# Performance work log

Measured on AMD Instinct MI355X. Metric: run time of the kernel, lower is better.

Reference implementation:

```python
"""Hybrid bidirectional encoder trunk with parallel head groups (Hymba-style integration).

Each layer: x -> RMSNorm -> ONE combined input projection whose columns are partitioned into
  group A: windowed grouped-query attention (|i-j| <= 128, per-head learned sink logit, rotary on full head dim)
  group B: multi-head latent attention (low-rank q / kv compression, decoupled shared rotary key)
The two group outputs are concatenated and passed through ONE output projection, then added to the residual.
Then RMSNorm -> dense SwiGLU FFN -> residual add. One final RMSNorm.
Two request batches share all parameters:
  x_prompt (BATCH, SEQ, D_MODEL) -> y_prompt (BATCH, SEQ, D_MODEL)
  x_sample (DEC_BATCH, DEC_SEQ, D_MODEL) -> y_sample (DEC_BATCH, DEC_SEQ, D_MODEL)
"""
import math
import jax, jax.numpy as jnp
from jax import lax
import numpy as np

D_MODEL = 1024
BATCH = 4
SEQ = 8192
DEPTH = 1
DEC_BATCH = 4
DEC_SEQ = 4096

EPS = 1e-6
ROPE_THETA = 10000.0
BLOCK = 128
WINDOW = 128
HA = 8
KVA = 2
GA = HA // KVA
DA = 64
HB = 8
Q_RANK = 384
KV_RANK = 256
DN = 64
DR = 32
DV = 64
SPLIT_SIZES = (HA * DA, KVA * DA, KVA * DA, Q_RANK, KV_RANK, DR)
D_IN = sum(SPLIT_SIZES)
D_MIX = HA * DA + HB * DV
D_FF = int(math.ceil(8 * D_MODEL / 3 / 256) * 256)
NEG = -1e30


def rms_norm(x, g):
    xf = x.astype(jnp.float32)
    y = xf * lax.rsqrt(jnp.mean(xf * xf, axis=-1, keepdims=True) + EPS)
    return (y * g.astype(jnp.float32)).astype(x.dtype)


def rope_tables(seq, dim):
    inv = 1.0 / (ROPE_THETA ** (jnp.arange(0, dim, 2, dtype=jnp.float32) / dim))
    ang = jnp.arange(seq, dtype=jnp.float32)[:, None] * inv[None, :]
    return jnp.cos(ang), jnp.sin(ang)


def apply_rope(x, cos, sin):
    xf = x.astype(jnp.float32)
    half = x.shape[-1] // 2
    x1, x2 = xf[..., :half], xf[..., half:]
    c = cos[None, :, None, :]
    s = sin[None, :, None, :]
    return jnp.concatenate([x1 * c - x2 * s, x2 * c + x1 * s], axis=-1).astype(x.dtype)


def window_gqa_sink(q, k, v, sink):
    B, S = q.shape[0], q.shape[1]
    nb = S // BLOCK
    qb = q.reshape(B, nb, BLOCK, KVA, GA, DA)
    pad = ((0, 0), (BLOCK, BLOCK), (0, 0), (0, 0))

    def bands(t):
        tb = jnp.pad(t, pad).reshape(B, nb + 2, BLOCK, KVA, DA)
        return jnp.concatenate([tb[:, :-2], tb[:, 1:-1], tb[:, 2:]], axis=2)

    kb, vb = bands(k), bands(v)
    s = jnp.einsum('bnqkgd,bnskd->bnkgqs', qb, kb).astype(jnp.float32) * (DA ** -0.5)
    blk = jnp.arange(nb)[:, None, None] * BLOCK
    qpos = blk + jnp.arange(BLOCK)[None, :, None]
    kpos = blk - BLOCK + jnp.arange(3 * BLOCK)[None, None, :]
    valid = (jnp.abs(qpos - kpos) <= WINDOW) & (kpos >= 0) & (kpos < S)
    s = jnp.where(valid[None, :, None, None], s, NEG)
    sink_l = sink.astype(jnp.float32).reshape(KVA, GA)[None, None, :, :, None, None]
    m = jnp.maximum(jnp.max(s, axis=-1, keepdims=True), sink_l)
    p = jnp.exp(s - m)
    denom = jnp.sum(p, axis=-1, keepdims=True) + jnp.exp(sink_l - m)
    o = jnp.einsum('bnkgqs,bnskd->bnqkgd', (p / denom).astype(v.dtype), vb)
    return o.reshape(B, S, HA * DA)


def mla(c_q, c_kv, k_rope, cq_g, w_uq, ckv_g, w_ukv, cos_r, sin_r):
    B, S = c_q.shape[0], c_q.shape[1]
    q = (rms_norm(c_q, cq_g) @ w_uq).reshape(B, S, HB, DN + DR)
    q_nope = q[..., :DN]
    q_rope = apply_rope(q[..., DN:], cos_r, sin_r)
    kv = (rms_norm(c_kv, ckv_g) @ w_ukv).reshape(B, S, HB, DN + DV)
    k_nope, v = kv[..., :DN], kv[..., DN:]
    k_r = apply_rope(k_rope[:, :, None, :], cos_r, sin_r)[:, :, 0]
    nb = S // BLOCK
    qn = q_nope.reshape(B, nb, BLOCK, HB, DN).transpose(1, 0, 2, 3, 4)
    qr = q_rope.reshape(B, nb, BLOCK, HB, DR).transpose(1, 0, 2, 3, 4)
    scale = (DN + DR) ** -0.5

    def block(args):
        qn_b, qr_b = args
        s = (jnp.einsum('bqhd,bshd->bhqs', qn_b, k_nope)
             + jnp.einsum('bqhr,bsr->bhqs', qr_b, k_r)).astype(jnp.float32) * scale
        p = jax.nn.softmax(s, axis=-1)
        return jnp.einsum('bhqs,bshd->bqhd', p.astype(v.dtype), v)

    o = lax.map(block, (qn, qr))
    return o.transpose(1, 0, 2, 3, 4).reshape(B, S, HB * DV)


def encoder_layer(x, cos_a, sin_a, cos_r, sin_r, g_mix, w_in, sink, cq_g, w_uq, ckv_g, w_ukv,
                  w_o, g_ffn, w_gate, w_up, w_down):
    B, S = x.shape[0], x.shape[1]
    h = rms_norm(x, g_mix)
    z = h @ w_in
    idx = list(np.cumsum(SPLIT_SIZES)[:-1])
    qa, ka, va, c_q, c_kv, k_rope = jnp.split(z, idx, axis=-1)
    qa = apply_rope(qa.reshape(B, S, HA, DA), cos_a, sin_a)
    ka = apply_rope(ka.reshape(B, S, KVA, DA), cos_a, sin_a)
    va = va.reshape(B, S, KVA, DA)
    o_a = window_gqa_sink(qa, ka, va, sink)
    o_b = mla(c_q, c_kv, k_rope, cq_g, w_uq, ckv_g, w_ukv, cos_r, sin_r)
    x = x + jnp.concatenate([o_a, o_b], axis=-1) @ w_o
    h = rms_norm(x, g_ffn)
    x = x + (jax.nn.silu(h @ w_gate) * (h @ w_up)) @ w_down
    return x


def trunk(x, g_mix, w_in, sink, cq_g, w_uq, ckv_g, w_ukv, w_o, g_ffn, w_gate, w_up, w_down, g_final):
    S = x.shape[1]
    cos_a, sin_a = rope_tables(S, DA)
    cos_r, sin_r = rope_tables(S, DR)
    for l in range(DEPTH):
        x = encoder_layer(x, cos_a, sin_a, cos_r, sin_r, g_mix[l], w_in[l], sink[l], cq_g[l], w_uq[l],
                          ckv_g[l], w_ukv[l], w_o[l], g_ffn[l], w_gate[l], w_up[l], w_down[l])
    return rms_norm(x, g_final)


def setup_inputs(seed: int = 0) -> dict:
    key = jax.random.key(seed)
    ks = jax.random.split(key, 16)
    f32 = jnp.float32

    def nrm(k, shape, scale):
        return jax.random.normal(k, shape, f32) * scale

    def gain(k, n):
        return 1.0 + 0.01 * jax.random.normal(k, (DEPTH, n), f32)

    return {
        "x_prompt": jax.random.normal(ks[0], (BATCH, SEQ, D_MODEL), f32),
        "x_sample": jax.random.normal(ks[1], (DEC_BATCH, DEC_SEQ, D_MODEL), f32),
        "g_mix": gain(ks[2], D_MODEL),
        "w_in": nrm(ks[3], (DEPTH, D_MODEL, D_IN), D_MODEL ** -0.5),
        "sink": nrm(ks[4], (DEPTH, HA), 0.5),
        "cq_g": gain(ks[5], Q_RANK),
        "w_uq": nrm(ks[6], (DEPTH, Q_RANK, HB * (DN + DR)), Q_RANK ** -0.5),
        "ckv_g": gain(ks[7], KV_RANK),
        "w_ukv": nrm(ks[8], (DEPTH, KV_RANK, HB * (DN + DV)), KV_RANK ** -0.5),
        "w_o": nrm(ks[9], (DEPTH, D_MIX, D_MODEL), D_MIX ** -0.5),
        "g_ffn": gain(ks[10], D_MODEL),
        "w_gate": nrm(ks[11], (DEPTH, D_MODEL, D_FF), D_MODEL ** -0.5),
        "w_up": nrm(ks[12], (DEPTH, D_MODEL, D_FF), D_MODEL ** -0.5),
        "w_down": nrm(ks[13], (DEPTH, D_FF, D_MODEL), D_FF ** -0.5),
        "g_final": 1.0 + 0.01 * jax.random.normal(ks[14], (D_MODEL,), f32),
    }


def reference(x_prompt, x_sample, g_mix, w_in, sink, cq_g, w_uq, ckv_g, w_ukv, w_o, g_ffn,
              w_gate, w_up, w_down, g_final):
    y_prompt = trunk(x_prompt, g_mix, w_in, sink, cq_g, w_uq, ckv_g, w_ukv, w_o, g_ffn,
                     w_gate, w_up, w_down, g_final)
    y_sample = trunk(x_sample, g_mix, w_in, sink, cq_g, w_uq, ckv_g, w_ukv, w_o, g_ffn,
                     w_gate, w_up, w_down, g_final)
    return (y_prompt, y_sample)
```

## Files before the change

### kernel.hip

```cpp
#include <hip/hip_runtime.h>
#include <hip/hip_cooperative_groups.h>
#include <cstdio>
#include <cstdint>
namespace cg = cooperative_groups;

typedef unsigned short bf16_t;
typedef short bf16x8 __attribute__((ext_vector_type(8)));
typedef float f32x4 __attribute__((ext_vector_type(4)));
typedef unsigned u32x4 __attribute__((ext_vector_type(4)));
#define LAS __attribute__((address_space(3)))

constexpr int M = 49152, MPROMPT = 32768, DM = 1024;
constexpr int DIN = 1440, DINP = 1536;
constexpr int HA = 8, HB = 8, QRANK = 384, KVRANK = 256, WINDOW = 128;
constexpr int DFF = 2816, NGU = 2 * DFF;
constexpr float EPS = 1e-6f, LOG2E = 1.4426950408889634f;
constexpr float C2A = 0.125f * LOG2E;
constexpr float C2B = 0.10206207261596577f * LOG2E;

constexpr size_t MiB = 1u << 20;
constexpr size_t WS_COSA = 1 * MiB, WS_SINA = 2 * MiB, WS_COSR = 3 * MiB, WS_SINR = 3 * MiB + 512 * 1024;
constexpr size_t WS_RSTD0 = 4 * MiB;
constexpr size_t WS_WIN = 5 * MiB, WS_WUQ = 8 * MiB, WS_WUKV = 9 * MiB, WS_WO = 10 * MiB, WS_WGU = 12 * MiB, WS_WDOWN = 23 * MiB;
constexpr size_t WS_SS = 488 * MiB;
constexpr size_t WS_XB = 32 * MiB, WS_O = 32 * MiB;
constexpr size_t WS_QA = 128 * MiB, WS_KA = 176 * MiB, WS_VA = 188 * MiB, WS_CQ = 200 * MiB, WS_CKV = 236 * MiB;
constexpr size_t WS_QB = 260 * MiB, WS_K96 = 332 * MiB, WS_VB = 404 * MiB;
constexpr size_t WS_H = 128 * MiB, WS_ACT = 224 * MiB, WS_END = 493 * MiB;

__device__ __forceinline__ unsigned pk2(float lo, float hi) {
    typedef float f2 __attribute__((ext_vector_type(2))); typedef __bf16 b2 __attribute__((ext_vector_type(2)));
    f2 v = {lo, hi}; b2 b = __builtin_convertvector(v, b2); return __builtin_bit_cast(unsigned, b);
}
__device__ __forceinline__ float bf2f(unsigned h) { return __uint_as_float(h << 16); }
__device__ __forceinline__ void store8(bf16_t* p, const float* v) {
    u32x4 w; w.x = pk2(v[0], v[1]); w.y = pk2(v[2], v[3]); w.z = pk2(v[4], v[5]); w.w = pk2(v[6], v[7]); *(u32x4*)p = w;
}
__device__ __forceinline__ void row_info(int row, int& t, int& sbase, int& S) {
    if (row < MPROMPT) { S = 8192; t = row & 8191; sbase = row & ~8191; } else { S = 4096; t = row & 4095; sbase = row & ~4095; }
}
__device__ __forceinline__ float wave_sum(float v) {
#pragma unroll
    for (int o = 1; o < 64; o <<= 1) v += __shfl_xor(v, o);
    return v;
}
__device__ __forceinline__ float wave_max(float v) {
#pragma unroll
    for (int o = 1; o < 64; o <<= 1) v = fmaxf(v, __shfl_xor(v, o));
    return v;
}
__device__ __forceinline__ void rope4(float* v, const float* cs, const float* sn) {
    const f32x4 c = *(const f32x4*)cs, s = *(const f32x4*)sn;
#pragma unroll
    for (int i = 0; i < 4; ++i) { const float x1 = v[2 * i], x2 = v[2 * i + 1]; v[2 * i] = x1 * c[i] - x2 * s[i]; v[2 * i + 1] = x2 * c[i] + x1 * s[i]; }
}

__device__ __forceinline__ int map_win(int n) {
    if (n < 640) { const int hb = n & ~63, j = n & 63; return hb + (j >> 1) + 32 * (j & 1); }
    if (n < 1408) return n;
    if (n < 1440) { const int j = n - 1408; return 1408 + (j >> 1) + 16 * (j & 1); }
    return -1;
}
__device__ __forceinline__ int map_wuq(int n) { const int h = n / 96, j = n % 96; if (j < 64) return n; const int jj = j - 64; return h * 96 + 64 + (jj >> 1) + 16 * (jj & 1); }

struct EpiZ {
    const float *rstd0, *cosA, *sinA, *cosR, *sinR; bf16_t *QA, *KA, *VA, *CQ, *CKV, *K96; float* SS;
    __device__ __forceinline__ float rowscale(int row) const { return rstd0[row]; }
    __device__ __forceinline__ void operator()(int row, int c, float* v, float s) const {
        if (c >= DIN) return;
#pragma unroll
        for (int i = 0; i < 8; ++i) v[i] *= s;
        int t, sb, S; row_info(row, t, sb, S);
        if (c < 640) {
            const int j0 = (c & 63) >> 1; rope4(v, cosA + t * 32 + j0, sinA + t * 32 + j0);
            if (c < 512) {
#pragma unroll
                for (int i = 0; i < 8; ++i) v[i] *= C2A;
                store8(QA + (size_t)row * 512 + c, v);
            } else store8(KA + (size_t)row * 128 + (c - 512), v);
        } else if (c < 768) store8(VA + (size_t)row * 128 + (c - 640), v);
        else if (c < 1408) {
            float ss = 0.f;
#pragma unroll
            for (int i = 0; i < 8; ++i) ss += v[i] * v[i];
            ss += __shfl_xor(ss, 16); ss += __shfl_xor(ss, 32);
            if ((c & 31) == 0) SS[(size_t)row * 24 + ((c - 768) >> 5)] = ss;
            if (c < 1152) store8(CQ + (size_t)row * QRANK + (c - 768), v); else store8(CKV + (size_t)row * KVRANK + (c - 1152), v);
        } else {
            const int jc = c - 1408, j0 = jc >> 1; rope4(v, cosR + t * 16 + j0, sinR + t * 16 + j0);
#pragma unroll
            for (int h = 0; h < HB; ++h) store8(K96 + (size_t)row * 768 + h * 96 + 64 + jc, v);
        }
    }
};
struct EpiQ {
    const float *SS, *cosR, *sinR; bf16_t* QB;
    __device__ __forceinline__ float rowscale(int row) const {
        const f32x4* p = (const f32x4*)(SS + (size_t)row * 24); const f32x4 a = p[0], b = p[1], c = p[2];
        const float s = ((a.x + a.y) + (a.z + a.w)) + ((b.x + b.y) + (b.z + b.w)) + ((c.x + c.y) + (c.z + c.w));
        return C2B / sqrtf(s * (1.0f / QRANK) + EPS);
    }
    __device__ __forceinline__ void operator()(int row, int c, float* v, float s) const {
#pragma unroll
        for (int i = 0; i < 8; ++i) v[i] *= s;
        const int j = c % 96;
        if (j >= 64) { int t, sb, S; row_info(row, t, sb, S); const int j0 = (j - 64) >> 1; rope4(v, cosR + t * 16 + j0, sinR + t * 16 + j0); }
        store8(QB + (size_t)row * 768 + c, v);
    }
};
struct EpiKV {
    const float* SS; bf16_t *K96, *VB;
    __device__ __forceinline__ float rowscale(int row) const {
        const f32x4* p = (const f32x4*)(SS + (size_t)row * 24 + 12); const f32x4 a = p[0], b = p[1];
        const float s = ((a.x + a.y) + (a.z + a.w)) + ((b.x + b.y) + (b.z + b.w));
        return 1.0f / sqrtf(s * (1.0f / KVRANK) + EPS);
    }
    __device__ __forceinline__ void operator()(int row, int c, float* v, float s) const {
#pragma unroll
        for (int i = 0; i < 8; ++i) v[i] *= s;
        const int h = c >> 7, j = c & 127;
        if (j < 64) store8(K96 + (size_t)row * 768 + h * 96 + j, v); else store8(VB + (size_t)row * 512 + h * 64 + (j - 64), v);
    }
};
struct EpiRes {
    const float *base_p, *base_s; float* out;
    __device__ __forceinline__ float rowscale(int) const { return 1.f; }
    __device__ __forceinline__ void operator()(int row, int c, float* v, float) const {
        const float* bb = row < MPROMPT ? base_p + (size_t)row * DM : base_s + (size_t)(row - MPROMPT) * DM;
        const f32x4* b = (const f32x4*)(bb + c); f32x4* o = (f32x4*)(out + (size_t)row * DM + c);
        const f32x4 b0 = b[0], b1 = b[1];
        o[0] = (f32x4){v[0] + b0.x, v[1] + b0.y, v[2] + b0.z, v[3] + b0.w}; o[1] = (f32x4){v[4] + b1.x, v[5] + b1.y, v[6] + b1.z, v[7] + b1.w};
    }
};
struct EpiGU {
    bf16_t* ACT;
    __device__ __forceinline__ float rowscale(int) const { return 1.f; }
    __device__ __forceinline__ void operator()(int row, int c, const float* g, const float* u, float) const {
        float a[8];
#pragma unroll
        for (int i = 0; i < 8; ++i) a[i] = g[i] * __builtin_amdgcn_rcpf(1.0f + __builtin_amdgcn_exp2f(-LOG2E * g[i])) * u[i];
        store8(ACT + (size_t)row * DFF + 128 * (c >> 8) + (c & 127), a);
    }
};

namespace pg8 {
#define PG8_LAS __attribute__((address_space(3)))
typedef unsigned short bf16_t;
typedef short bf16x8 __attribute__((ext_vector_type(8)));
typedef float f32x4 __attribute__((ext_vector_type(4)));
typedef unsigned u32x4 __attribute__((ext_vector_type(4)));
constexpr int BM = 256, BK = 64, HALF = 128, HTB = HALF * BK * 2  , STAGE_BYTES = 8 * HTB, NXCD = 8, WGM = 8;

__host__ __device__ __forceinline__ int lds_byte(int r, int c) { const int st = (r >> 4) * 2 + (c >> 5), rr = r & 15, cc = c & 31, ob = rr * 64 + cc * 2; return st * 1024 + (ob ^ (((ob >> 9) & 1) << 5)); }
__host__ __device__ __forceinline__ void stage_rc(int b, int& R, int& C) { const int st = b / 1024, sb = b % 1024, swz = sb ^ (((sb >> 9) & 1) << 5); R = (st >> 1) * 16 + swz / 64; C = (st & 1) * 32 + (swz % 64) / 2; }
__host__ __device__ __forceinline__ int perm32(int rho) { const int n = rho >> 4, i = rho & 15; return 8 * (i >> 2) + 4 * n + (i & 3); }

struct Unit { int pm, pn; };
struct Gemm { const bf16_t* A; const bf16_t* Bt; int M, N, K; };

struct StaticOrder {
    int nM, nN, nwg, G, c;
    __host__ __device__ void init(int M, int N, int G_, int c_) { nM = M / BM; nN = N / BM; nwg = nM * nN; G = G_; c = c_; }
    __host__ __device__ bool next(int i, Unit& u) const {
        const long L = (long)i * G + c; if (L >= nwg) return false;
        int wgid = (int)L; { const int q = nwg / NXCD, r = nwg % NXCD, xcd = wgid % NXCD, off = wgid / NXCD; wgid = (xcd < r ? xcd * (q + 1) : r * (q + 1) + (xcd - r) * q) + off; }
        const int nig = WGM * nN, gid = wgid / nig, fm = gid * WGM, gsz = (nM - fm) < WGM ? (nM - fm) : WGM;
        u.pm = fm + ((wgid % nig) % gsz); u.pn = (wgid % nig) / gsz; return true;
    }
    __device__ __forceinline__ void a_ready(const Unit&) const {}
    __device__ __forceinline__ void done(const Unit&) const {}
};

template <class Epi, class Sched, bool ALIGN_EPI = false, bool SP2 = false>
// ... 222 lines not shown
    for (int r = 1; r < 16; ++r) pmax = fmaxf(pmax, p0[r]);
#pragma unroll
    for (int r = 0; r < 16; ++r) pmax = fmaxf(pmax, p1[r]);
    { auto rr = __builtin_amdgcn_permlane32_swap(__float_as_uint(pmax), __float_as_uint(pmax), false, false); pmax = fmaxf(__uint_as_float(rr[0]), __uint_as_float(rr[1])); }
    float mn;
    if (__builtin_expect(__all(pmax - m_reg <= THR), 1)) { mn = m_reg; alpha = 1.f; }
    else { mn = fmaxf(m_reg, pmax); alpha = __builtin_amdgcn_exp2f(m_reg - mn); m_reg = mn; }
#pragma unroll
    for (int r = 0; r < 16; ++r) p0[r] -= mn;
#pragma unroll
    for (int r = 0; r < 16; ++r) p1[r] -= mn;
#pragma unroll
    for (int r = 0; r < 16; ++r) p0[r] = __builtin_amdgcn_exp2f(p0[r]);
}
__device__ __forceinline__ void finishSM(f32x16& p0, f32x16& p1, float alpha, float& l_reg, bf16x8& pa0, bf16x8& pa1, bf16x8& pa2, bf16x8& pa3) {
#pragma unroll
    for (int r = 0; r < 16; ++r) p1[r] = __builtin_amdgcn_exp2f(p1[r]);
    float ps = 0.f;
#pragma unroll
    for (int r = 0; r < 16; ++r) ps += p0[r];
#pragma unroll
    for (int r = 0; r < 16; ++r) ps += p1[r];
    { auto rr = __builtin_amdgcn_permlane32_swap(__float_as_uint(ps), __float_as_uint(ps), false, false); ps = __uint_as_float(rr[0]) + __uint_as_float(rr[1]); }
    l_reg = l_reg * alpha + ps;
#define ATT_PK4(P, BASE, OUT) do { const unsigned a0 = pk2(P[BASE + 0], P[BASE + 1]), a1 = pk2(P[BASE + 2], P[BASE + 3]), b0 = pk2(P[BASE + 4], P[BASE + 5]), b1 = pk2(P[BASE + 6], P[BASE + 7]); \
        auto r0 = __builtin_amdgcn_permlane32_swap(a0, b0, false, false); auto r1 = __builtin_amdgcn_permlane32_swap(a1, b1, false, false); \
        u32x4 w = {r0[0], r1[0], r0[1], r1[1]}; OUT = __builtin_bit_cast(bf16x8, w); } while (0)
    ATT_PK4(p0, 0, pa0); ATT_PK4(p0, 8, pa1); ATT_PK4(p1, 0, pa2); ATT_PK4(p1, 8, pa3);
#undef ATT_PK4
}
template <int DQK>
__device__ __forceinline__ void qkt(f32x16& p0, f32x16& p1, const LAS unsigned char* Kl, const bf16x8* qr, int r32, int hi) {
    p0 = f32x16{}; p1 = f32x16{};
#pragma unroll
    for (int d0 = 0; d0 < DQK / 16; ++d0) {
        const bf16x8 b0 = *(const LAS bf16x8*)(Kl + (2 * d0 + hi) * KCH + r32 * 16);
        const bf16x8 b1 = *(const LAS bf16x8*)(Kl + (2 * d0 + hi) * KCH + (32 + r32) * 16);
        p0 = __builtin_amdgcn_mfma_f32_32x32x16_bf16(b0, qr[d0], p0, 0, 0, 0);
        p1 = __builtin_amdgcn_mfma_f32_32x32x16_bf16(b1, qr[d0], p1, 0, 0, 0);
    }
}
__device__ __forceinline__ int v_st(int k, int c) { const int kk = (k & ~0xC) | ((k & 4) << 1) | ((k & 8) >> 1); return ((kk >> 3) * 2 + (c >> 5)) * 512 + ((kk & 7) * 32 + (c & 31)) * 2; }
__device__ __forceinline__ int v_rd_base(int lane) { return ((lane & 3) << 3) | (((lane >> 2) & 3) << 6) | (((lane >> 4) & 1) << 5) | (((lane >> 5) & 1) << 8); }
constexpr int v_rd_off(int d0, int ks, int half) { return d0 * 512 + ks * 2048 + half * 1024; }
template <int OFF> __device__ __forceinline__ s16x4 tr_read(int vb) { s16x4 r; asm volatile("ds_read_b64_tr_b16 %0, %1 offset:%2" : "=&v"(r) : "v"(vb), "i"(OFF) : "memory"); return r; }
template <int D0> __device__ __forceinline__ void pv_one(f32x16& od, int vb, bf16x8 pa0, bf16x8 pa1, bf16x8 pa2, bf16x8 pa3) {
    const s16x4 l0 = tr_read<v_rd_off(D0, 0, 0)>(vb), h0 = tr_read<v_rd_off(D0, 0, 1)>(vb), l1 = tr_read<v_rd_off(D0, 1, 0)>(vb), h1 = tr_read<v_rd_off(D0, 1, 1)>(vb);
    const s16x4 l2 = tr_read<v_rd_off(D0, 2, 0)>(vb), h2 = tr_read<v_rd_off(D0, 2, 1)>(vb), l3 = tr_read<v_rd_off(D0, 3, 0)>(vb), h3 = tr_read<v_rd_off(D0, 3, 1)>(vb);
    asm volatile("s_waitcnt lgkmcnt(0)" ::: "memory"); ATT_SBAR();
#define ATT_PK(L, H) (bf16x8){L[0], L[1], L[2], L[3], H[0], H[1], H[2], H[3]}
    od = __builtin_amdgcn_mfma_f32_32x32x16_bf16(pa0, ATT_PK(l0, h0), od, 0, 0, 0);
    od = __builtin_amdgcn_mfma_f32_32x32x16_bf16(pa1, ATT_PK(l1, h1), od, 0, 0, 0);
    od = __builtin_amdgcn_mfma_f32_32x32x16_bf16(pa2, ATT_PK(l2, h2), od, 0, 0, 0);
    od = __builtin_amdgcn_mfma_f32_32x32x16_bf16(pa3, ATT_PK(l3, h3), od, 0, 0, 0);
#undef ATT_PK
}
__device__ __forceinline__ void band_mask(f32x16& p0, f32x16& p1, int dq, int hi) {
#pragma unroll
    for (int r = 0; r < 16; ++r) { const int d0 = dq - crow(r, hi), d1 = d0 - 32;
        if (d0 > WINDOW || d0 < -WINDOW) p0[r] = -1e30f; if (d1 > WINDOW || d1 < -WINDOW) p1[r] = -1e30f; }
}

template <int DQK, bool WIN>
__device__ __forceinline__ void attn_unit(LAS unsigned char* lds, const bf16_t* __restrict__ Qb, int ldq, const bf16_t* __restrict__ Kh, int ldk, const bf16_t* __restrict__ Vh, int ldv,
                                          bf16_t* __restrict__ Ob, int NT, int qk0, float m0, float l0) {
    constexpr int NCH = DQK / 8, NPK = 64 * NCH;
    int tid_ = threadIdx.x; asm volatile("" : "+v"(tid_));
    const int tid = tid_, lane = tid & 63, r32 = lane & 31, hi = lane >> 5; const int wid = __builtin_amdgcn_readfirstlane(tid >> 6);
    LAS unsigned char* K_lds = lds + L_K; LAS unsigned char* V_lds = lds + L_V;
    LAS float* wsf = (LAS float*)(lds + L_WS) + wid * 64;
    float m_reg = m0, l_reg = l0; f32x16 o[2] = {}; bf16x8 qr[DQK / 16];
    const bf16_t* Qw = Qb + (size_t)(wid * 32 + r32) * ldq + hi * 8;
#pragma unroll
    for (int d0 = 0; d0 < DQK / 16; ++d0) qr[d0] = *(const bf16x8*)(Qw + d0 * 16);
    const int kk0 = tid / NCH, kc0 = tid % NCH, kk1 = (512 + tid) / NCH, kc1 = (512 + tid) % NCH;
    const bool two = (NPK > 512) && (tid < NPK - 512);
    const int kst0 = kc0 * KCH + kk0 * 16, kst1 = kc1 * KCH + kk1 * 16;
    const int vk = tid >> 3, vc = (tid & 7) * 8, vst = v_st(vk, vc);
    const int vb0 = (int)(uintptr_t)(V_lds) + v_rd_base(lane);
    struct { bf16x8 k0, k1, v; } sr_[2];
#define ATT_SLOAD(i, kb) do { sr_[i].k0 = *(const bf16x8*)(Kh + (size_t)((kb) + kk0) * ldk + kc0 * 8); if (two) sr_[i].k1 = *(const bf16x8*)(Kh + (size_t)((kb) + kk1) * ldk + kc1 * 8); \
        sr_[i].v = *(const bf16x8*)(Vh + (size_t)((kb) + vk) * ldv + vc); } while (0)
#define ATT_SWRITE(b, i) do { *(LAS bf16x8*)(K_lds + (b) * KBUF + kst0) = sr_[i].k0; if (two) *(LAS bf16x8*)(K_lds + (b) * KBUF + kst1) = sr_[i].k1; \
        *(LAS bf16x8*)(V_lds + (b) * VBUF + vst) = sr_[i].v; } while (0)
#define ATT_RESC(a) do { if (__any((a) < 1.f)) { if (hi == 0) wsf[r32] = (a); asm volatile("s_waitcnt lgkmcnt(0)" ::: "memory"); \
        _Pragma("unroll") for (int d = 0; d < 2; ++d) _Pragma("unroll") for (int r = 0; r < 16; ++r) o[d][r] *= wsf[crow(r, hi)]; } } while (0)
#define ATT_MASK(P0, P1, t) do { if (WIN) band_mask(P0, P1, qk0 + wid * 32 + r32 - (t) * 64, hi); } while (0)
    f32x16 pA0, pA1, pB0, pB1; float alA, alB; bf16x8 pa0, pa1, pa2, pa3;
    ATT_SLOAD(0, 0); asm volatile("s_waitcnt vmcnt(0)" ::: "memory"); ATT_SWRITE(0, 0); __syncthreads();
    qkt<DQK>(pA0, pA1, K_lds, qr, r32, hi); ATT_MASK(pA0, pA1, 0); partialSM(pA0, pA1, m_reg, alA);
    ATT_SLOAD(1, 64); if (2 < NT) ATT_SLOAD(0, 128);
    ATT_SWRITE(1, 1); __syncthreads();
    for (int j = 1; j + 1 < NT; j += 2) {
        ATT_SBAR(); qkt<DQK>(pB0, pB1, K_lds + KBUF, qr, r32, hi); ATT_MASK(pB0, pB1, j);
        finishSM(pA0, pA1, alA, l_reg, pa0, pa1, pa2, pa3); ATT_SBAR();
        ATT_SLOAD(1, (j + 2) * 64); ATT_SBAR();
        pv_one<0>(o[0], vb0, pa0, pa1, pa2, pa3); pv_one<1>(o[1], vb0, pa0, pa1, pa2, pa3); partialSM(pB0, pB1, m_reg, alB);
        __syncthreads(); ATT_SWRITE(0, 0);
        ATT_RESC(alB); __syncthreads();
        ATT_SBAR(); qkt<DQK>(pA0, pA1, K_lds, qr, r32, hi); ATT_MASK(pA0, pA1, j + 1);
        finishSM(pB0, pB1, alB, l_reg, pa0, pa1, pa2, pa3); ATT_SBAR();
        if (j + 3 < NT) ATT_SLOAD(0, (j + 3) * 64); ATT_SBAR();
        pv_one<0>(o[0], vb0 + VBUF, pa0, pa1, pa2, pa3); pv_one<1>(o[1], vb0 + VBUF, pa0, pa1, pa2, pa3); partialSM(pA0, pA1, m_reg, alA);
        __syncthreads(); ATT_SWRITE(1, 1);
        ATT_RESC(alA); __syncthreads();
    }
    ATT_SBAR(); qkt<DQK>(pB0, pB1, K_lds + KBUF, qr, r32, hi); ATT_MASK(pB0, pB1, NT - 1);
    finishSM(pA0, pA1, alA, l_reg, pa0, pa1, pa2, pa3); ATT_SBAR();
    pv_one<0>(o[0], vb0, pa0, pa1, pa2, pa3); pv_one<1>(o[1], vb0, pa0, pa1, pa2, pa3); partialSM(pB0, pB1, m_reg, alB);
    __syncthreads(); ATT_RESC(alB);
    finishSM(pB0, pB1, alB, l_reg, pa0, pa1, pa2, pa3); ATT_SBAR();
    pv_one<0>(o[0], vb0 + VBUF, pa0, pa1, pa2, pa3); pv_one<1>(o[1], vb0 + VBUF, pa0, pa1, pa2, pa3);
    if (hi == 0) wsf[32 + r32] = l_reg; asm volatile("s_waitcnt lgkmcnt(0)" ::: "memory");
    float rli[16];
#pragma unroll
    for (int r = 0; r < 16; ++r) rli[r] = __builtin_amdgcn_rcpf(wsf[32 + crow(r, hi)]);
    { LAS bf16_t* stg = (LAS bf16_t*)(lds + L_OST) + wid * 2048;
#pragma unroll
      for (int r = 0; r < 16; ++r) { const int orow = crow(r, hi);
#pragma unroll
        for (int d0 = 0; d0 < 2; ++d0) stg[orow * 64 + d0 * 32 + r32] = (bf16_t)(pk2(o[d0][r] * rli[r], 0.f) & 0xffffu); }
      asm volatile("s_waitcnt lgkmcnt(0)" ::: "memory");
      bf16_t* Ow = Ob + (size_t)(wid * 32) * DM;
#pragma unroll
      for (int i = 0; i < 4; ++i) { const int row = i * 8 + (lane >> 3), ch = lane & 7; const u32x4 v = *(const LAS u32x4*)(stg + row * 64 + ch * 8); *(u32x4*)(Ow + (size_t)row * DM + ch * 8) = v; } }
    __syncthreads();
#undef ATT_SLOAD
#undef ATT_SWRITE
#undef ATT_RESC
#undef ATT_MASK
}
#undef ATT_SBAR
}

template <int WHICH>
__device__ __forceinline__ void p0_transpose_item(const float* __restrict__ W, const float* __restrict__ W2, const float* __restrict__ gain, int K, int Nsrc, int NP, bf16_t* __restrict__ WT,
                                                  LAS float* scr, int item, int lane) {
    const int nblk = NP / 32, kb = item / nblk, nb = item % nblk, k0 = 64 * kb, n0 = 32 * nb;
    const int n = n0 + (lane & 31);
    const float* s = W; int c;
    if (WHICH == 3) { const int t = n >> 8, r = n & 255; if (r < 128) c = 128 * t + r; else { c = 128 * t + r - 128; s = W2; } }
    else if (WHICH == 0) c = map_win(n); else if (WHICH == 1) c = map_wuq(n); else c = n;
#pragma unroll 8
    for (int i = 0; i < 32; ++i) { const int kk = 2 * i + (lane >> 5); float v = 0.f; if (c >= 0) { v = s[(size_t)(k0 + kk) * Nsrc + c]; if (gain) v *= gain[k0 + kk]; } scr[kk * 33 + (lane & 31)] = v; }
    LDS_WAIT(); asm volatile("" ::: "memory");
    const int c8 = lane & 7;
#pragma unroll
    for (int j = 0; j < 4; ++j) { const int nn = (lane >> 3) + 8 * j; const LAS float* q = scr + (8 * c8) * 33 + nn;
        u32x4 o; o.x = pk2(q[0 * 33], q[1 * 33]); o.y = pk2(q[2 * 33], q[3 * 33]); o.z = pk2(q[4 * 33], q[5 * 33]); o.w = pk2(q[6 * 33], q[7 * 33]);
        *(u32x4*)(WT + (size_t)(n0 + nn) * K + k0 + 8 * c8) = o; }
    LDS_WAIT(); asm volatile("" ::: "memory");
}

#ifndef PHMASK
#define PHMASK 0xFFFF
#endif
struct Args { const float* in[15]; float* out; unsigned char* ws; };

__global__ void __launch_bounds__(NTHREADS, 2) mega_fwd(Args args) {
    extern __shared__ __attribute__((aligned(16))) unsigned char lds_raw[];
    LAS unsigned char* lds = (LAS unsigned char*)lds_raw;
    cg::grid_group grid = cg::this_grid();
    const int tid = threadIdx.x, lane = tid & 63, wave = __builtin_amdgcn_readfirstlane(tid >> 6);
    const int G = gridDim.x, bx = blockIdx.x, vcu = (G % 8 == 0) ? (bx % 8) * (G / 8) + bx / 8 : bx;
    const int gw = vcu * NWAVES + wave, NGW = G * NWAVES;
    unsigned char* ws = args.ws;
    const float *xp = args.in[0], *xs = args.in[1], *g_mix = args.in[2], *w_in = args.in[3], *sink = args.in[4], *cq_g = args.in[5], *w_uq = args.in[6], *ckv_g = args.in[7], *w_ukv = args.in[8],
                *w_o = args.in[9], *g_ffn = args.in[10], *w_gate = args.in[11], *w_up = args.in[12], *w_down = args.in[13], *g_final = args.in[14];
    float* out = args.out;
    float *cosA = (float*)(ws + WS_COSA), *sinA = (float*)(ws + WS_SINA), *cosR = (float*)(ws + WS_COSR), *sinR = (float*)(ws + WS_SINR);
    float *rstd0 = (float*)(ws + WS_RSTD0), *SS = (float*)(ws + WS_SS);
    bf16_t *Wt_in = (bf16_t*)(ws + WS_WIN), *Wt_uq = (bf16_t*)(ws + WS_WUQ), *Wt_ukv = (bf16_t*)(ws + WS_WUKV), *Wt_o = (bf16_t*)(ws + WS_WO), *Wt_gu = (bf16_t*)(ws + WS_WGU), *Wt_down = (bf16_t*)(ws + WS_WDOWN);
    bf16_t *XB = (bf16_t*)(ws + WS_XB), *OB = (bf16_t*)(ws + WS_O), *QA = (bf16_t*)(ws + WS_QA), *KA = (bf16_t*)(ws + WS_KA), *VA = (bf16_t*)(ws + WS_VA), *CQ = (bf16_t*)(ws + WS_CQ), *CKV = (bf16_t*)(ws + WS_CKV);
    bf16_t *QB = (bf16_t*)(ws + WS_QB), *K96 = (bf16_t*)(ws + WS_K96), *VB = (bf16_t*)(ws + WS_VB), *H = (bf16_t*)(ws + WS_H), *ACT = (bf16_t*)(ws + WS_ACT);

    {
        LAS float* scr = (LAS float*)(lds + wave * 16384);
        constexpr int I_IN = (DM / 64) * (DINP / 32), I_UQ = (QRANK / 64) * (768 / 32), I_UKV = (KVRANK / 64) * (1024 / 32), I_O = (DM / 64) * (DM / 32), I_GU = (DM / 64) * (NGU / 32), I_DN = (DFF / 64) * (DM / 32);
        constexpr int NITEMS = I_IN + I_UQ + I_UKV + I_O + I_GU + I_DN;
        for (int it = gw; it < NITEMS; it += NGW) {
            int r = it;
            if (r < I_IN) { p0_transpose_item<0>(w_in, nullptr, g_mix, DM, DIN, DINP, Wt_in, scr, r, lane); continue; } r -= I_IN;
            if (r < I_UQ) { p0_transpose_item<1>(w_uq, nullptr, cq_g, QRANK, 768, 768, Wt_uq, scr, r, lane); continue; } r -= I_UQ;
            if (r < I_UKV) { p0_transpose_item<2>(w_ukv, nullptr, ckv_g, KVRANK, 1024, 1024, Wt_ukv, scr, r, lane); continue; } r -= I_UKV;
            if (r < I_O) { p0_transpose_item<2>(w_o, nullptr, nullptr, DM, DM, DM, Wt_o, scr, r, lane); continue; } r -= I_O;
            if (r < I_GU) { p0_transpose_item<3>(w_gate, w_up, g_ffn, DM, DFF, NGU, Wt_gu, scr, r, lane); continue; } r -= I_GU;
            p0_transpose_item<2>(w_down, nullptr, nullptr, DFF, DM, DM, Wt_down, scr, r, lane);
        }
        for (int i = (vcu * NTHREADS + tid); i < 8192 * 32; i += G * NTHREADS) {
            { const int pos = i >> 5, j = i & 31; const double inv = pow(10000.0, -(double)j / 32.0); const double a = (double)pos * inv; cosA[i] = (float)cos(a); sinA[i] = (float)sin(a); }
            if (i < 8192 * 16) { const int pos = i >> 4, j = i & 15; const double inv = pow(10000.0, -(double)j / 16.0); const double a = (double)pos * inv; cosR[i] = (float)cos(a); sinR[i] = (float)sin(a); }
        }
        for (int row = gw; row < M; row += NGW) {
            const float* xrow = row < MPROMPT ? xp + (size_t)row * DM : xs + (size_t)(row - MPROMPT) * DM;
            const f32x4* xr = (const f32x4*)xrow + lane;
            f32x4 v[4]; float s = 0.f;
#pragma unroll
            for (int j = 0; j < 4; ++j) { v[j] = xr[64 * j]; s += (v[j].x * v[j].x + v[j].y * v[j].y) + (v[j].z * v[j].z + v[j].w * v[j].w); }
            s = wave_sum(s);
            if (lane == 0) rstd0[row] = 1.0f / sqrtf(s * (1.0f / DM) + EPS);
            unsigned long long* o8 = (unsigned long long*)(XB + (size_t)row * DM) + lane;
#pragma unroll
            for (int j = 0; j < 4; ++j) o8[64 * j] = (unsigned long long)pk2(v[j].x, v[j].y) | ((unsigned long long)pk2(v[j].z, v[j].w) << 32);
        }
    }
    grid.sync();

#if PHMASK & 2
    { int kz = DM; asm volatile("" : "+s"(kz)); pg8::Gemm g{XB, Wt_in, M, DINP, kz}; pg8::StaticOrder S; S.init(M, DINP, G, bx);
      EpiRow8<EpiZ> E{{rstd0, cosA, sinA, cosR, sinR, QA, KA, VA, CQ, CKV, K96, SS}};
      pg8::gemm_phase<EpiRow8<EpiZ>, pg8::StaticOrder, true, true>(lds, g, S, E); }
#endif
    grid.sync();

#if PHMASK & 4
    { int kq = QRANK; asm volatile("" : "+s"(kq)); pg8::Gemm g{CQ, Wt_uq, M, 768, kq}; pg8::StaticOrder S; S.init(M, 768, G, bx);
      EpiRow8<EpiQ> E{{SS, cosR, sinR, QB}};
      pg8::gemm_phase<EpiRow8<EpiQ>, pg8::StaticOrder, true, true>(lds, g, S, E); }
#endif
#if PHMASK & 8
    { int kk = KVRANK; asm volatile("" : "+s"(kk)); pg8::Gemm g{CKV, Wt_ukv, M, 1024, kk}; pg8::StaticOrder S; S.init(M, 1024, G, bx);
      EpiRow8<EpiKV> E{{SS, K96, VB}};
      pg8::gemm_phase<EpiRow8<EpiKV>, pg8::StaticOrder, true, true>(lds, g, S, E); }
#endif
    grid.sync();

#if PHMASK & 16
#ifdef ATTN_NAIVE
    for (int it = bx; it < (M / 16) * HA; it += G) attn_naive_item<64, true>(lds, (it >> 3) * 16, it & 7, QA, 512, KA, 128, VA, 128, OB, 0, sink);
    for (int it = bx; it < (M / 16) * HB; it += G) attn_naive_item<96, false>(lds, (it >> 3) * 16, it & 7, QB, 768, K96, 768, VB, 512, OB, 512, nullptr);
#else
    for (int w = vcu; w < 12 * 256; w += G) {
        const int r = w >> 8, v = w & 255;
        if (r < 4) {
            const int bh = (v >> 5) * 4 + r, qb = v & 31, b = bh >> 3, h = bh & 7; const size_t q0 = (size_t)b * 8192 + qb * 256, sb = (size_t)b * 8192;
            att::attn_unit<96, false>(lds, QB + q0 * 768 + h * 96, 768, K96 + sb * 768 + h * 96, 768, VB + sb * 512 + h * 64, 512, OB + q0 * DM + 512 + h * 64, 128, 0, -1e30f, 0.f);
        } else if (r < 6) {
            const int idx = (v & 31) + 32 * (r - 4), bh = (v >> 5) * 4 + (idx >> 4), qb = idx & 15, b = bh >> 3, h = bh & 7; const size_t sb = (size_t)MPROMPT + (size_t)b * 4096, q0 = sb + qb * 256;
            att::attn_unit<96, false>(lds, QB + q0 * 768 + h * 96, 768, K96 + sb * 768 + h * 96, 768, VB + sb * 512 + h * 64, 512, OB + q0 * DM + 512 + h * 64, 64, 0, -1e30f, 0.f);
        } else {
            const int u = v * 6 + (r - 6), rb = u >> 3, h = u & 7, q0 = rb * 256; int t, sb, S; row_info(q0, t, sb, S);
            const int ks = max(sb, q0 - WINDOW), ke = min(sb + S, q0 + 256 + WINDOW);
            att::attn_unit<64, true>(lds, QA + (size_t)q0 * 512 + h * 64, 512, KA + (size_t)ks * 128 + (h >> 2) * 64, 128, VA + (size_t)ks * 128 + (h >> 2) * 64, 128, OB + (size_t)q0 * DM + h * 64,
                                     (ke - ks) >> 6, q0 - ks, sink[h] * LOG2E, 1.f);
        }
    }
#endif
#endif
    grid.sync();

#if PHMASK & 32
    { int ko = DM; asm volatile("" : "+s"(ko)); pg8::Gemm g{OB, Wt_o, M, DM, ko}; pg8::StaticOrder S; S.init(M, DM, G, bx);
      EpiRow8<EpiRes> E{{xp, xs, out}};
      pg8::gemm_phase<EpiRow8<EpiRes>, pg8::StaticOrder, true, true>(lds, g, S, E); }
#endif
    grid.sync();
    for (int row = gw; row < M; row += NGW) {
        const f32x4* xr = (const f32x4*)(out + (size_t)row * DM) + lane;
        f32x4 v[4]; float s = 0.f;
#pragma unroll
        for (int j = 0; j < 4; ++j) { v[j] = xr[64 * j]; s += (v[j].x * v[j].x + v[j].y * v[j].y) + (v[j].z * v[j].z + v[j].w * v[j].w); }
        const float r = 1.0f / sqrtf(wave_sum(s) * (1.0f / DM) + EPS);
        unsigned long long* o8 = (unsigned long long*)(H + (size_t)row * DM) + lane;
#pragma unroll
        for (int j = 0; j < 4; ++j) o8[64 * j] = (unsigned long long)pk2(v[j].x * r, v[j].y * r) | ((unsigned long long)pk2(v[j].z * r, v[j].w * r) << 32);
    }
    grid.sync();

#if PHMASK & 64
    { int kg = DM; asm volatile("" : "+s"(kg)); pg8::Gemm g{H, Wt_gu, M, NGU, kg}; pg8::StaticOrder S; S.init(M, NGU, G, bx);
      EpiDual8<EpiGU> E{{ACT}};
      pg8::gemm_phase<EpiDual8<EpiGU>, pg8::StaticOrder, true, true>(lds, g, S, E); }
#endif
    grid.sync();

#if PHMASK & 128
    { int kd = DFF; asm volatile("" : "+s"(kd)); pg8::Gemm g{ACT, Wt_down, M, DM, kd}; pg8::StaticOrder S; S.init(M, DM, G, bx);
      EpiRow8<EpiRes> E{{out, out + (size_t)MPROMPT * DM, out}};
      pg8::gemm_phase<EpiRow8<EpiRes>, pg8::StaticOrder, true, true>(lds, g, S, E); }
#endif
    grid.sync();

    for (int row = gw; row < M; row += NGW) {
        f32x4* xr = (f32x4*)(out + (size_t)row * DM) + lane; const f32x4* gr = (const f32x4*)g_final + lane;
        f32x4 v[4]; float s = 0.f;
#pragma unroll
        for (int j = 0; j < 4; ++j) { v[j] = xr[64 * j]; s += (v[j].x * v[j].x + v[j].y * v[j].y) + (v[j].z * v[j].z + v[j].w * v[j].w); }
        const float r = 1.0f / sqrtf(wave_sum(s) * (1.0f / DM) + EPS);
#pragma unroll
        for (int j = 0; j < 4; ++j) xr[64 * j] = v[j] * r * gr[64 * j];
    }
}

extern "C" void kernel_launch(void* const* d_in, const int* in_sizes, int n_in, void* d_out, int out_size, void* d_ws, size_t ws_size, hipStream_t stream) {
    static int grid = 0;
    if (grid == 0) {
        if (n_in != 15 || in_sizes[0] != MPROMPT * DM || in_sizes[1] != (M - MPROMPT) * DM || out_size != M * DM || ws_size < WS_END) {
            fprintf(stderr, "kernel_launch: unexpected shapes: n_in %d in0 %d in1 %d out %d ws %zu (need %zu)\n", n_in, n_in > 0 ? in_sizes[0] : -1, n_in > 1 ? in_sizes[1] : -1, out_size, ws_size, (size_t)WS_END);
            grid = -1; return;
        }
        int dev = 0, cus = 0, per_cu = 0;
        if (hipGetDevice(&dev) != hipSuccess || hipDeviceGetAttribute(&cus, hipDeviceAttributeMultiprocessorCount, dev) != hipSuccess) { fprintf(stderr, "kernel_launch: device query failed\n"); grid = -1; return; }
        if (hipFuncSetAttribute((const void*)mega_fwd, hipFuncAttributeMaxDynamicSharedMemorySize, LDS_BYTES) != hipSuccess) { fprintf(stderr, "kernel_launch: hipFuncSetAttribute failed\n"); grid = -1; return; }
        if (hipOccupancyMaxActiveBlocksPerMultiprocessor(&per_cu, (const void*)mega_fwd, NTHREADS, LDS_BYTES) != hipSuccess || per_cu < 1) { fprintf(stderr, "kernel_launch: occupancy query says %d blocks per CU\n", per_cu); grid = -1; return; }
        grid = cus;
    }
    if (grid < 0) return;
    Args a{};
    for (int i = 0; i < 15; ++i) a.in[i] = (const float*)d_in[i];
    a.out = (float*)d_out; a.ws = (unsigned char*)d_ws;
    void* kargs[] = {&a};
    const hipError_t e = hipLaunchCooperativeKernel((const void*)mega_fwd, dim3(grid), dim3(NTHREADS), kargs, LDS_BYTES, stream);
    if (e != hipSuccess) fprintf(stderr, "kernel_launch: cooperative launch failed: %s (grid %d)\n", hipGetErrorString(e), grid);
}
```

Before: 2.753 ms.

## Replace grid.sync with hierarchical per-XCD atomic barrier

Swaps most cooperative-groups grid syncs for a custom two-level barrier. Blocks first arrive on a per-XCD counter, and one leader per XCD then arrives on a top-level counter, with spin-waits that have a timeout. The goal is to cut grid-wide barrier latency across the chiplets. In exchange it adds a memset of the control area before every launch, and it carries correctness risk from relaxed atomics and the timeout escape.

```diff
diff --git a/kernel.hip b/kernel.hip
--- a/kernel.hip
+++ b/kernel.hip
@@ -19,6 +19,8 @@
 constexpr float C2B = 0.10206207261596577f * LOG2E;
 
 constexpr size_t MiB = 1u << 20;
+constexpr size_t WS_CTL = 0, CTL_ZERO_BYTES = 128 * 1024;
+constexpr int CW_BAR = 1024;
 constexpr size_t WS_COSA = 1 * MiB, WS_SINA = 2 * MiB, WS_COSR = 3 * MiB, WS_SINR = 3 * MiB + 512 * 1024;
 constexpr size_t WS_RSTD0 = 4 * MiB;
 constexpr size_t WS_WIN = 5 * MiB, WS_WUQ = 8 * MiB, WS_WUKV = 9 * MiB, WS_WO = 10 * MiB, WS_WGU = 12 * MiB, WS_WDOWN = 23 * MiB;
@@ -547,6 +549,74 @@
     LDS_WAIT(); asm volatile("" ::: "memory");
 }
 
+#define XB_TMO      128
+#define XB_XCNT(j)  (256  + 64 * (j))
+#define XB_XSUB(j)  (1280 + 64 * (j))
+#define XB_XGEN(j)  (2304 + 64 * (j))
+#define XB_TOP      3328
+#define XB_TOPGEN   3392
+#define XCD_BAR_WORDS 3456
+#define XB_SPIN_CAP (1u << 18)
+
+__device__ __forceinline__ unsigned xb_ld(unsigned* p)              { return __hip_atomic_load(p, __ATOMIC_RELAXED, __HIP_MEMORY_SCOPE_AGENT); }
+__device__ __forceinline__ unsigned xb_add(unsigned* p, unsigned v) { return __hip_atomic_fetch_add(p, v, __ATOMIC_RELAXED, __HIP_MEMORY_SCOPE_AGENT); }
+__device__ __forceinline__ unsigned xb_xcc_id() { return (unsigned)__builtin_amdgcn_s_getreg((3 << 11) | 20) & 0xFu; }
+#define XB_SPIN(cond, bar) do { unsigned _sp = 0; while (cond) { __builtin_amdgcn_s_sleep(1); \
+    if ((++_sp & 255u) == 0u) { if (xb_ld(&(bar)[XB_TMO])) break; if (_sp > XB_SPIN_CAP) { atomicAdd(&(bar)[XB_TMO], 1u); break; } } } } while (0)
+
+struct XcdBarrier {
+    unsigned* bar; unsigned x;
+    volatile LAS unsigned* st;
+};
+
+__device__ __forceinline__ XcdBarrier xcd_barrier_post(unsigned* bar, volatile LAS unsigned* st) {
+    XcdBarrier b; b.bar = bar; b.x = xb_xcc_id(); b.st = st;
+    if (threadIdx.x == 0) (void)xb_add(&bar[XB_XCNT(b.x)], 1u);
+    return b;
+}
+__device__ __forceinline__ void xcd_barrier_complete(unsigned* bar, unsigned x, unsigned& nloc, unsigned& nx) {
+    const unsigned G = gridDim.x * gridDim.y * gridDim.z;
+    unsigned sum, cnt, mine, sp = 0u;
+    for (;;) {
+        sum = 0u; cnt = 0u; mine = 0u;
+#pragma unroll
+        for (unsigned j = 0; j < 16; ++j) { const unsigned c = xb_ld(&bar[XB_XCNT(j)]); sum += c; cnt += (c > 0u) ? 1u : 0u; mine = (j == x) ? c : mine; }
+        if (sum == G) break;
+        __builtin_amdgcn_s_sleep(1);
+        if ((++sp & 255u) == 0u) { if (xb_ld(&bar[XB_TMO])) break; if (sp > XB_SPIN_CAP) { atomicAdd(&bar[XB_TMO], 1u); break; } }
+    }
+    nloc = mine > 0u ? mine : 1u; nx = cnt > 0u ? cnt : 1u;
+}
+
+__device__ __forceinline__ void xcd_barrier(const XcdBarrier& b) {
+    asm volatile("s_waitcnt vmcnt(0)" ::: "memory");
+    __syncthreads();
+    if (threadIdx.x == 0) {
+        unsigned* bar = b.bar;
+        __builtin_amdgcn_s_waitcnt(0);
+        unsigned nloc = b.st[0], nx = b.st[1];
+        if (nloc == 0u) { xcd_barrier_complete(bar, b.x, nloc, nx); b.st[0] = nloc; b.st[1] = nx; }
+        const unsigned old = xb_add(&bar[XB_XSUB(b.x)], 1u);
+        const unsigned gen = old / nloc;
+        if (old + 1u == (gen + 1u) * nloc) {
+            __builtin_amdgcn_fence(__ATOMIC_RELEASE, "agent");
+            asm volatile("s_waitcnt vmcnt(0)" ::: "memory");
+            const unsigned og = xb_add(&bar[XB_TOP], 1u);
+            const unsigned tg = og / nx;
+            if (og + 1u == (tg + 1u) * nx) xb_add(&bar[XB_TOPGEN], 1u);
+            else XB_SPIN(xb_ld(&bar[XB_TOPGEN]) == tg, bar);
+            __builtin_amdgcn_fence(__ATOMIC_ACQUIRE, "agent");
+            xb_add(&bar[XB_XGEN(b.x)], 1u);
+            asm volatile("s_waitcnt vmcnt(0)" ::: "memory");
+        } else {
+            XB_SPIN(xb_ld(&bar[XB_XGEN(b.x)]) == gen, bar);
+            __builtin_amdgcn_fence(__ATOMIC_ACQUIRE, "agent");
+            asm volatile("s_waitcnt vmcnt(0)" ::: "memory");
+        }
+    }
+    __syncthreads();
+}
+
 #ifndef PHMASK
 #define PHMASK 0xFFFF
 #endif
@@ -560,6 +630,10 @@
     const int G = gridDim.x, bx = blockIdx.x, vcu = (G % 8 == 0) ? (bx % 8) * (G / 8) + bx / 8 : bx;
     const int gw = vcu * NWAVES + wave, NGW = G * NWAVES;
     unsigned char* ws = args.ws;
+    volatile LAS unsigned* MISC = (volatile LAS unsigned*)(lds + RING_BYTES);
+    if (tid < 64) MISC[tid] = 0u;
+    __syncthreads();
+    XcdBarrier xbar = xcd_barrier_post((unsigned*)(ws + WS_CTL) + CW_BAR, MISC + 8);
     const float *xp = args.in[0], *xs = args.in[1], *g_mix = args.in[2], *w_in = args.in[3], *sink = args.in[4], *cq_g = args.in[5], *w_uq = args.in[6], *ckv_g = args.in[7], *w_ukv = args.in[8],
                 *w_o = args.in[9], *g_ffn = args.in[10], *w_gate = args.in[11], *w_up = args.in[12], *w_down = args.in[13], *g_final = args.in[14];
     float* out = args.out;
@@ -606,7 +680,7 @@
       EpiRow8<EpiZ> E{{rstd0, cosA, sinA, cosR, sinR, QA, KA, VA, CQ, CKV, K96, SS}};
       pg8::gemm_phase<EpiRow8<EpiZ>, pg8::StaticOrder, true, true>(lds, g, S, E); }
 #endif
-    grid.sync();
+    xcd_barrier(xbar);
 
 #if PHMASK & 4
     { int kq = QRANK; asm volatile("" : "+s"(kq)); pg8::Gemm g{CQ, Wt_uq, M, 768, kq}; pg8::StaticOrder S; S.init(M, 768, G, bx);
@@ -618,7 +692,7 @@
       EpiRow8<EpiKV> E{{SS, K96, VB}};
       pg8::gemm_phase<EpiRow8<EpiKV>, pg8::StaticOrder, true, true>(lds, g, S, E); }
 #endif
-    grid.sync();
+    xcd_barrier(xbar);
 
 #if PHMASK & 16
 #ifdef ATTN_NAIVE
@@ -642,14 +716,14 @@
     }
 #endif
 #endif
-    grid.sync();
+    xcd_barrier(xbar);
 
 #if PHMASK & 32
     { int ko = DM; asm volatile("" : "+s"(ko)); pg8::Gemm g{OB, Wt_o, M, DM, ko}; pg8::StaticOrder S; S.init(M, DM, G, bx);
       EpiRow8<EpiRes> E{{xp, xs, out}};
       pg8::gemm_phase<EpiRow8<EpiRes>, pg8::StaticOrder, true, true>(lds, g, S, E); }
 #endif
-    grid.sync();
+    xcd_barrier(xbar);
     for (int row = gw; row < M; row += NGW) {
         const f32x4* xr = (const f32x4*)(out + (size_t)row * DM) + lane;
         f32x4 v[4]; float s = 0.f;
@@ -660,21 +734,21 @@
 #pragma unroll
         for (int j = 0; j < 4; ++j) o8[64 * j] = (unsigned long long)pk2(v[j].x * r, v[j].y * r) | ((unsigned long long)pk2(v[j].z * r, v[j].w * r) << 32);
     }
-    grid.sync();
+    xcd_barrier(xbar);
 
 #if PHMASK & 64
     { int kg = DM; asm volatile("" : "+s"(kg)); pg8::Gemm g{H, Wt_gu, M, NGU, kg}; pg8::StaticOrder S; S.init(M, NGU, G, bx);
       EpiDual8<EpiGU> E{{ACT}};
       pg8::gemm_phase<EpiDual8<EpiGU>, pg8::StaticOrder, true, true>(lds, g, S, E); }
 #endif
-    grid.sync();
+    xcd_barrier(xbar);
 
 #if PHMASK & 128
     { int kd = DFF; asm volatile("" : "+s"(kd)); pg8::Gemm g{ACT, Wt_down, M, DM, kd}; pg8::StaticOrder S; S.init(M, DM, G, bx);
       EpiRow8<EpiRes> E{{out, out + (size_t)MPROMPT * DM, out}};
       pg8::gemm_phase<EpiRow8<EpiRes>, pg8::StaticOrder, true, true>(lds, g, S, E); }
 #endif
-    grid.sync();
+    xcd_barrier(xbar);
 
     for (int row = gw; row < M; row += NGW) {
         f32x4* xr = (f32x4*)(out + (size_t)row * DM) + lane; const f32x4* gr = (const f32x4*)g_final + lane;
@@ -701,6 +775,7 @@
         grid = cus;
     }
     if (grid < 0) return;
+    if (hipMemsetAsync((char*)d_ws + WS_CTL, 0, CTL_ZERO_BYTES, stream) != hipSuccess) { fprintf(stderr, "kernel_launch: hipMemsetAsync failed\n"); return; }
     Args a{};
     for (int i = 0; i < 15; ++i) a.in[i] = (const float*)d_in[i];
     a.out = (float*)d_out; a.ws = (unsigned char*)d_ws;
```

After: 2.586 ms. 6.1% less time.
